# Kernel optimization log

Measured on AMD Instinct MI355X. Metric: run time of the kernel, lower is better.

Reference implementation:

```python
import jax, jax.numpy as jnp
from jax import lax
import numpy as np

D_MODEL = 1024
BATCH = 8
SEQ = 8192
DEPTH = 1

HEAD_DIM = 64
NSA_HEADS = 8
NSA_KV_HEADS = 2
NSA_GROUP = NSA_HEADS // NSA_KV_HEADS
NSA_WIDTH = NSA_HEADS * HEAD_DIM
KV_WIDTH = NSA_KV_HEADS * HEAD_DIM
N_BRANCH = 3
CMP_LEN = 32
CMP_STRIDE = 16
SEL_BLOCK = 64
SEL_TOPK = 16
WINDOW = 512
FORCE_SCORE = 1e4
POOL_WINDOWS = (2, 4, 8, 16)
POOL_GROUPS = 4
POOL_GROUP_DIM = 64
POOL_WIDTH = POOL_GROUPS * POOL_GROUP_DIM
MEM_HEADS = 4
MEM_LEN = 256
MEM_WIDTH = MEM_HEADS * HEAD_DIM
MIX_WIDTH = NSA_WIDTH + POOL_WIDTH + MEM_WIDTH
ROPE_THETA = 500000.0
ROPE_DIM = HEAD_DIM // 4
EPS = 1e-6
Q_BLOCK = 32
IN_SPLITS = (NSA_WIDTH, 6 * KV_WIDTH, NSA_HEADS * N_BRANCH, NSA_WIDTH,
             POOL_WIDTH, POOL_WIDTH, MEM_WIDTH, MEM_WIDTH)
IN_WIDTH = sum(IN_SPLITS)


def rms_norm(x, g):
    x32 = x.astype(jnp.float32)
    y = x32 * lax.rsqrt(jnp.mean(x32 * x32, axis=-1, keepdims=True) + EPS)
    return (y * g.astype(jnp.float32)).astype(x.dtype)


def partial_rope(x, pos):
    half = ROPE_DIM // 2
    inv_freq = ROPE_THETA ** (-jnp.arange(half, dtype=jnp.float32) / half)
    ang = pos.astype(jnp.float32)[:, None, :, None] * inv_freq
    cos, sin = jnp.cos(ang), jnp.sin(ang)
    x32 = x.astype(jnp.float32)
    x1, x2 = x32[..., :half], x32[..., half:ROPE_DIM]
    out = jnp.concatenate([x1 * cos - x2 * sin, x1 * sin + x2 * cos, x32[..., ROPE_DIM:]], axis=-1)
    return out.astype(x.dtype)


def masked_softmax(s, mask):
    s = jnp.where(mask, s, -jnp.inf)
    m = jnp.max(s, axis=-1, keepdims=True)
    m = jnp.where(jnp.isfinite(m), m, 0.0)
    e = jnp.where(mask, jnp.exp(s - m), 0.0)
    return e / jnp.maximum(jnp.sum(e, axis=-1, keepdims=True), jnp.finfo(jnp.float32).tiny)


def compress_blocks(kv_raw, pos_emb, w1, w2):
    S = kv_raw.shape[1]
    nc = (S - CMP_LEN) // CMP_STRIDE + 1
    idx = np.arange(nc)[:, None] * CMP_STRIDE + np.arange(CMP_LEN)[None, :]
    blocks = kv_raw[:, idx] + pos_emb[None, None, :, None, :]
    hid = jax.nn.gelu(jnp.einsum('bnlgd,lde->bgne', blocks, w1))
    return jnp.einsum('bgne,ef->bgnf', hid, w2)


def cmp_to_sel_map(nc, ns):
    c0 = np.arange(nc) * CMP_STRIDE
    c1 = c0 + CMP_LEN
    s0 = np.arange(ns) * SEL_BLOCK
    s1 = s0 + SEL_BLOCK
    ov = np.clip(np.minimum(c1[:, None], s1[None, :]) - np.maximum(c0[:, None], s0[None, :]), 0, None)
    return (ov / CMP_LEN).astype(np.float32)


def nsa_mixer(q_n, kv_n, gate_n, positions, g_q_nsa, g_k_cmp, g_k_slc, g_k_win,
              cmp_pos_k, w_cmp_k1, w_cmp_k2, cmp_pos_v, w_cmp_v1, w_cmp_v2):
    B, S, _ = q_n.shape
    G, R, hd = NSA_KV_HEADS, NSA_GROUP, HEAD_DIM
    dt = q_n.dtype
    scale = HEAD_DIM ** -0.5
    nc = (S - CMP_LEN) // CMP_STRIDE + 1
    ns = S // SEL_BLOCK
    top_n = min(SEL_TOPK, ns)

    q = q_n.reshape(B, S, NSA_HEADS, hd).transpose(0, 2, 1, 3)
    q = partial_rope(rms_norm(q, g_q_nsa), positions)
    kv = kv_n.reshape(B, S, 6, G, hd)
    kc_raw, vc_raw = kv[:, :, 0], kv[:, :, 1]
    k_s, v_s = kv[:, :, 2].transpose(0, 2, 1, 3), kv[:, :, 3].transpose(0, 2, 1, 3)
    k_w, v_w = kv[:, :, 4].transpose(0, 2, 1, 3), kv[:, :, 5].transpose(0, 2, 1, 3)

    end_idx = np.arange(nc) * CMP_STRIDE + CMP_LEN - 1
    k_c = compress_blocks(kc_raw, cmp_pos_k, w_cmp_k1, w_cmp_k2)
    k_c = partial_rope(rms_norm(k_c, g_k_cmp), positions[:, end_idx])
    v_c = compress_blocks(vc_raw, cmp_pos_v, w_cmp_v1, w_cmp_v2)

    k_s = partial_rope(rms_norm(k_s, g_k_slc), positions)
    kb = k_s.reshape(B, G, ns, SEL_BLOCK, hd)
    vb = v_s.reshape(B, G, ns, SEL_BLOCK, hd)

    k_w = partial_rope(rms_norm(k_w, g_k_win), positions)
    pad = ((0, 0), (0, 0), (WINDOW, 0), (0, 0))
    kw_pad, vw_pad = jnp.pad(k_w, pad), jnp.pad(v_w, pad)

    gates = jax.nn.sigmoid(gate_n.astype(jnp.float32)).reshape(B, S, NSA_HEADS, N_BRANCH)
    gates = gates.transpose(0, 2, 1, 3).astype(dt)

    sel_map = jnp.asarray(cmp_to_sel_map(nc, ns))
    end_idx_j = jnp.asarray(end_idx)
    blk = jnp.arange(ns)
    b_ix = jnp.arange(B)[:, None, None, None]
    g_ix = jnp.arange(G)[None, :, None, None]

    def query_block(i):
        start = i * Q_BLOCK
        t = start + jnp.arange(Q_BLOCK)
        qb = lax.dynamic_slice_in_dim(q, start, Q_BLOCK, axis=2).reshape(B, G, R, Q_BLOCK, hd)

        s_c = jnp.einsum('bgrqd,bgnd->bgrqn', qb, k_c, preferred_element_type=jnp.float32) * scale
        c_mask = end_idx_j[None, :] <= t[:, None]
        p_c = masked_softmax(s_c, c_mask)
        o_c = jnp.einsum('bgrqn,bgnd->bgrqd', p_c.astype(dt), v_c)

        imp = jnp.einsum('bgqn,nj->bgqj', jnp.sum(p_c, axis=2), sel_map)
        cur = t // SEL_BLOCK
        forced = (blk[None, :] == 0) | (blk[None, :] == cur[:, None]) | (blk[None, :] == cur[:, None] - 1)
        valid = blk[None, :] <= cur[:, None]
        imp = jnp.where(forced, FORCE_SCORE, jnp.where(valid, imp, -1.0))
        _, sel = lax.top_k(imp, top_n)
        ks_g = kb[b_ix, g_ix, sel]
        vs_g = vb[b_ix, g_ix, sel]
        s_pos = (sel[..., None] * SEL_BLOCK + jnp.arange(SEL_BLOCK)).reshape(B, G, Q_BLOCK, top_n * SEL_BLOCK)
        s_mask = (s_pos <= t[None, None, :, None])[:, :, None]
        s_s = jnp.einsum('bgrqd,bgqkld->bgrqkl', qb, ks_g, preferred_element_type=jnp.float32)
        s_s = s_s.reshape(B, G, R, Q_BLOCK, top_n * SEL_BLOCK) * scale
        p_s = masked_softmax(s_s, s_mask).reshape(B, G, R, Q_BLOCK, top_n, SEL_BLOCK)
        o_s = jnp.einsum('bgrqkl,bgqkld->bgrqd', p_s.astype(dt), vs_g)

        kw_blk = lax.dynamic_slice_in_dim(kw_pad, start, WINDOW + Q_BLOCK, axis=2)
        vw_blk = lax.dynamic_slice_in_dim(vw_pad, start, WINDOW + Q_BLOCK, axis=2)
        kpos = start - WINDOW + jnp.arange(WINDOW + Q_BLOCK)
        w_mask = (kpos[None, :] <= t[:, None]) & (kpos[None, :] > t[:, None] - WINDOW) & (kpos[None, :] >= 0)
        s_w = jnp.einsum('bgrqd,bgkd->bgrqk', qb, kw_blk, preferred_element_type=jnp.float32) * scale
        p_w = masked_softmax(s_w, w_mask)
        o_w = jnp.einsum('bgrqk,bgkd->bgrqd', p_w.astype(dt), vw_blk)

        gb = lax.dynamic_slice_in_dim(gates, start, Q_BLOCK, axis=2).reshape(B, G, R, Q_BLOCK, N_BRANCH)
        o = gb[..., 0:1] * o_c + gb[..., 1:2] * o_s + gb[..., 2:3] * o_w
        return o.reshape(B, NSA_HEADS, Q_BLOCK, hd)

    o_blocks = lax.map(query_block, jnp.arange(S // Q_BLOCK))
    return o_blocks.transpose(1, 0, 3, 2, 4).reshape(B, S, NSA_WIDTH)


def pool_mixer(v_p, w_pool, pool_scale):
    B, S, _ = v_p.shape
    v32 = v_p.reshape(B, S, POOL_GROUPS, POOL_GROUP_DIM).astype(jnp.float32)
    cs = jnp.cumsum(v32, axis=1)
    count_base = jnp.arange(1, S + 1, dtype=jnp.float32)
    pooled = []
    for g, w in enumerate(POOL_WINDOWS):
        c = cs[:, :, g]
        lower = jnp.pad(c[:, :S - w], ((0, 0), (w, 0), (0, 0)))
        cnt = jnp.minimum(count_base, float(w))[None, :, None]
        pooled.append((c - lower) / cnt - v32[:, :, g])
    pooled = jnp.stack(pooled, axis=2).astype(v_p.dtype)
    out = jnp.einsum('bsgc,gce->bsge', pooled, w_pool).reshape(B, S, POOL_WIDTH)
    return out * pool_scale


def memory_mixer(q_m, mem, g_mem, w_mem_kv, g_q_mem, g_k_mem):
    B, S, _ = q_m.shape
    M = mem.shape[1]
    scale = HEAD_DIM ** -0.5
    m_h = rms_norm(mem, g_mem)
    mkv = jnp.einsum('bmd,de->bme', m_h, w_mem_kv).reshape(B, M, 2, MEM_HEADS, HEAD_DIM)
    mk = rms_norm(mkv[:, :, 0], g_k_mem)
    mv = mkv[:, :, 1]
    mq = rms_norm(q_m.reshape(B, S, MEM_HEADS, HEAD_DIM), g_q_mem)
    s_m = jnp.einsum('bshd,bmhd->bhsm', mq, mk, preferred_element_type=jnp.float32) * scale
    p_m = jax.nn.softmax(s_m, axis=-1)
    return jnp.einsum('bhsm,bmhd->bshd', p_m.astype(q_m.dtype), mv).reshape(B, S, MEM_WIDTH)


def hybrid_layer(x, mem, positions, g_norm, w_in, g_q_nsa, g_k_cmp, g_k_slc, g_k_win,
                 cmp_pos_k, w_cmp_k1, w_cmp_k2, cmp_pos_v, w_cmp_v1, w_cmp_v2,
                 w_pool, pool_scale, g_mem, w_mem_kv, g_q_mem, g_k_mem, w_out):
    h = rms_norm(x, g_norm)
    proj = jnp.einsum('bsd,de->bse', h, w_in)
    split_at = np.cumsum(IN_SPLITS)[:-1].tolist()
    q_n, kv_n, gate_n, z_n, v_p, z_p, q_m, z_m = jnp.split(proj, split_at, axis=-1)
    o_nsa = nsa_mixer(q_n, kv_n, gate_n, positions, g_q_nsa, g_k_cmp, g_k_slc, g_k_win,
                      cmp_pos_k, w_cmp_k1, w_cmp_k2, cmp_pos_v, w_cmp_v1, w_cmp_v2)
    o_pool = pool_mixer(v_p, w_pool, pool_scale)
    o_mem = memory_mixer(q_m, mem, g_mem, w_mem_kv, g_q_mem, g_k_mem)
    y = jnp.concatenate([o_nsa * jax.nn.silu(z_n),
                         o_pool * jax.nn.silu(z_p),
                         o_mem * jax.nn.silu(z_m)], axis=-1)
    return x + jnp.einsum('bse,ed->bsd', y, w_out)


def setup_inputs(seed: int = 0) -> dict:
    key = jax.random.key(seed)
    ks = jax.random.split(key, 24)
    f32 = jnp.float32
    L = DEPTH

    def nrm(k, shape, s):
        return jax.random.normal(k, shape, f32) * s

    def gain(k, shape):
        return 1.0 + 0.01 * jax.random.normal(k, shape, f32)

    x = nrm(ks[0], (BATCH, SEQ, D_MODEL), 1.0)
    mem = nrm(ks[1], (BATCH, MEM_LEN, D_MODEL), 1.0)
    positions = (jnp.arange(SEQ, dtype=jnp.int32)[None, :]
                 + jax.random.randint(ks[2], (BATCH, 1), 0, 1024, dtype=jnp.int32))
    return {
        "x": x,
        "mem": mem,
        "positions": positions,
        "g_norm": gain(ks[3], (L, D_MODEL)),
        "w_in": nrm(ks[4], (L, D_MODEL, IN_WIDTH), D_MODEL ** -0.5),
        "g_q_nsa": gain(ks[5], (L, HEAD_DIM)),
        "g_k_cmp": gain(ks[6], (L, HEAD_DIM)),
        "g_k_slc": gain(ks[7], (L, HEAD_DIM)),
        "g_k_win": gain(ks[8], (L, HEAD_DIM)),
        "cmp_pos_k": nrm(ks[9], (L, CMP_LEN, HEAD_DIM), 0.1),
        "w_cmp_k1": nrm(ks[10], (L, CMP_LEN, HEAD_DIM, HEAD_DIM), (CMP_LEN * HEAD_DIM) ** -0.5),
        "w_cmp_k2": nrm(ks[11], (L, HEAD_DIM, HEAD_DIM), HEAD_DIM ** -0.5),
# ... rest of the reference not shown
```

## Files before the change

kernel.hip:

```cpp
#include <hip/hip_runtime.h>
#include <hip/hip_cooperative_groups.h>
#include <cstdio>
namespace cg = cooperative_groups;

#define DI __device__ __forceinline__
typedef unsigned short bf16_t;
typedef short bf16x8 __attribute__((ext_vector_type(8)));
typedef short s16x4 __attribute__((ext_vector_type(4)));
typedef float f32x4 __attribute__((ext_vector_type(4)));

#ifndef EN_POOL
#define EN_POOL 1
#endif
#ifndef EN_MEM
#define EN_MEM 1
#endif
#ifndef EN_NSA
#define EN_NSA 1
#endif
#ifndef EN_CMP
#define EN_CMP 1
#endif
#ifndef EN_SEL
#define EN_SEL 1
// ... 26 lines not shown
constexpr size_t OFF_BIASC = OFF_WPOOL + al256((size_t)4 * 64 * 64 * 2);
constexpr size_t OFF_ROPE  = OFF_BIASC + al256((size_t)128 * 4);
constexpr size_t OFF_QN    = OFF_ROPE  + al256((size_t)NTOK * 16 * 4);
constexpr size_t OFF_KCRAW = OFF_QN    + al256((size_t)NTOK * 512 * 2);
constexpr size_t OFF_VCRAW = OFF_KCRAW + al256((size_t)NTOK * 128 * 2);
constexpr size_t OFF_KS    = OFF_VCRAW + al256((size_t)NTOK * 128 * 2);
constexpr size_t OFF_VST   = OFF_KS    + al256((size_t)NTOK * 128 * 2);
constexpr size_t OFF_KW    = OFF_VST   + al256((size_t)NTOK * 128 * 2);
constexpr size_t OFF_VWT   = OFF_KW    + al256((size_t)NTOK * 128 * 2);
constexpr size_t OFF_ZS    = OFF_VWT   + al256((size_t)NTOK * 128 * 2);
constexpr size_t OFF_VP    = OFF_ZS    + al256((size_t)NTOK * 1024 * 2);
constexpr size_t OFF_QM    = OFF_VP    + al256((size_t)NTOK * 256 * 2);
constexpr size_t OFF_GATES = OFF_QM    + al256((size_t)NTOK * 256 * 2);
constexpr size_t OFF_KC    = OFF_GATES + al256((size_t)NTOK * 24 * 4);
constexpr size_t OFF_VCT   = OFF_KC    + al256((size_t)16 * NCP * 64 * 2);
constexpr size_t OFF_MK    = OFF_VCT   + al256((size_t)16 * 64 * NCP * 2);
constexpr size_t OFF_MVT   = OFF_MK    + al256((size_t)32 * MEML * 64 * 2);
constexpr size_t OFF_Y     = OFF_MVT   + al256((size_t)32 * 64 * MEML * 2);
constexpr size_t OFF_CNT   = OFF_Y     + al256((size_t)NTOK * 1024 * 2);
constexpr size_t WS_NEED   = OFF_CNT   + 256;

struct Params {
  const float* x; const float* mem; const int* pos;
  const float* g_norm; const float* w_in; const float* g_q_nsa; const float* g_k_cmp; const float* g_k_slc; const float* g_k_win;
  const float* cmp_pos_k; const float* w_cmp_k1; const float* w_cmp_k2; const float* cmp_pos_v; const float* w_cmp_v1; const float* w_cmp_v2;
  const float* w_pool; const float* pool_scale; const float* g_mem; const float* w_mem_kv; const float* g_q_mem; const float* g_k_mem; const float* w_out;
  float* out;
  unsigned char* ws;
};

DI int otid() { int t = threadIdx.x; asm volatile("" : "+v"(t)); return t; }
DI bf16_t f2bf(float f) { unsigned u = __float_as_uint(f); u += 0x7fffu + ((u >> 16) & 1u); return (bf16_t)(u >> 16); }
DI float bf2f(bf16_t h) { return __uint_as_float(((unsigned)h) << 16); }
DI unsigned pack2(float a, float b) { return (unsigned)f2bf(a) | ((unsigned)f2bf(b) << 16); }
DI f32x4 mfma16(bf16x8 a, bf16x8 b, f32x4 c) { return __builtin_amdgcn_mfma_f32_16x16x32_bf16(a, b, c, 0, 0, 0); }
DI float shx(float v, int m) { return __shfl_xor(v, m, 64); }
DI float silu_f(float z) { return z / (1.f + __expf(-z)); }
DI float sigmoid_f(float z) { return 1.f / (1.f + __expf(-z)); }
DI float gelu_tanh(float x) {
  float u = 0.7978845608028654f * (x + 0.044715f * x * x * x);
  float t = 1.f - 2.f / (__expf(2.f * u) + 1.f);
  return 0.5f * x * (1.f + t);
}
DI bf16x8 pack8(f32x4 a, f32x4 b) {
  uint4 p; p.x = pack2(a[0], a[1]); p.y = pack2(a[2], a[3]); p.z = pack2(b[0], b[1]); p.w = pack2(b[2], b[3]);
  return __builtin_bit_cast(bf16x8, p);
}
DI bf16x8 ld16(const void* p) { return *(const bf16x8*)p; }
DI bf16x8 ld8x2(const void* p0, const void* p1) {
  uint2 a = *(const uint2*)p0; uint2 b = *(const uint2*)p1;
  uint4 r; r.x = a.x; r.y = a.y; r.z = b.x; r.w = b.y;
  return __builtin_bit_cast(bf16x8, r);
}
DI void st4bf(bf16_t* dst, float a, float b, float c, float d) {
  uint2 v; v.x = pack2(a, b); v.y = pack2(c, d); *(uint2*)dst = v;
}

DI void p0_row_norm(const Params& P, int row) {
  const int lane = otid() & 63;
  const bool is_x = row < NTOK;
  const float* src = is_x ? (P.x + (size_t)row * DM) : (P.mem + (size_t)(row - NTOK) * DM);
  bf16_t* dst = is_x ? ((bf16_t*)(P.ws + OFF_XB) + (size_t)row * DM) : ((bf16_t*)(P.ws + OFF_MH) + (size_t)(row - NTOK) * DM);
  float4 v[4];
  float ss = 0.f;
#pragma unroll
  for (int u = 0; u < 4; ++u) {
    v[u] = *(const float4*)(src + lane * 4 + 256 * u);
// ... 79 lines not shown
  __syncthreads();
  if (tid == 0) ((float*)(P.ws + OFF_BIASC))[it] = red[0] + red[1] + red[2] + red[3];
  __syncthreads();
}

DI void gemm_mainloop(const bf16_t* __restrict__ A, const bf16_t* __restrict__ Bm, const int K, unsigned char* smem, f32x4 (&acc)[4][4]) {
  const int tid = otid(), lane = tid & 63, w = tid >> 6, l15 = lane & 15, lg = lane >> 4;
  const int wr = w >> 1, wc = w & 1;
  const int srow = tid >> 3, sc = tid & 7;
  uint4 ra0, ra1, ra2, ra3, rb0, rb1, rb2, rb3;
#pragma unroll
  for (int i = 0; i < 4; ++i)
#pragma unroll
    for (int j = 0; j < 4; ++j) acc[i][j] = (f32x4){0.f, 0.f, 0.f, 0.f};
  const bf16_t* ap = A + (size_t)srow * K + sc * 8;
  const bf16_t* bp = Bm + (size_t)srow * K + sc * 8;
  const int nk = K >> 6;
#define GLOAD(kt) { const bf16_t* a_ = ap + (kt) * 64; const bf16_t* b_ = bp + (kt) * 64; \
    ra0 = *(const uint4*)(a_); ra1 = *(const uint4*)(a_ + (size_t)32 * K); ra2 = *(const uint4*)(a_ + (size_t)64 * K); ra3 = *(const uint4*)(a_ + (size_t)96 * K); \
    rb0 = *(const uint4*)(b_); rb1 = *(const uint4*)(b_ + (size_t)32 * K); rb2 = *(const uint4*)(b_ + (size_t)64 * K); rb3 = *(const uint4*)(b_ + (size_t)96 * K); }
#define SWRITE(buf) { unsigned char* sa_ = smem + (buf) * 36864 + srow * 144 + sc * 16; \
    *(uint4*)(sa_) = ra0; *(uint4*)(sa_ + 32 * 144) = ra1; *(uint4*)(sa_ + 64 * 144) = ra2; *(uint4*)(sa_ + 96 * 144) = ra3; \
    *(uint4*)(sa_ + 18432) = rb0; *(uint4*)(sa_ + 18432 + 32 * 144) = rb1; *(uint4*)(sa_ + 18432 + 64 * 144) = rb2; *(uint4*)(sa_ + 18432 + 96 * 144) = rb3; }
  GLOAD(0);
  SWRITE(0);
  __syncthreads();
#pragma unroll 1
  for (int kt = 0; kt < nk; ++kt) {
    const int buf = kt & 1;
    const bool more = (kt + 1 < nk);
    if (more) GLOAD(kt + 1);
    const unsigned char* sa = smem + buf * 36864 + (64 * wr + l15) * 144 + lg * 16;
    const unsigned char* sb = smem + buf * 36864 + 18432 + (64 * wc + l15) * 144 + lg * 16;
#pragma unroll
    for (int ks = 0; ks < 2; ++ks) {
      bf16x8 af[4], bfr[4];
#pragma unroll
      for (int i = 0; i < 4; ++i) { af[i] = ld16(sa + i * 16 * 144 + ks * 64); bfr[i] = ld16(sb + i * 16 * 144 + ks * 64); }
#pragma unroll
      for (int i = 0; i < 4; ++i)
#pragma unroll
        for (int j = 0; j < 4; ++j) acc[i][j] = mfma16(af[i], bfr[j], acc[i][j]);
    }
    if (more) SWRITE(buf ^ 1);
    __syncthreads();
  }
#undef GLOAD
#undef SWRITE
}

DI void head_norm_rope(f32x4 (&acc)[4][4], const float* gain, const float* ropeT, int tok0, bool rope, float outscale) {
  const int lane = otid() & 63, l15 = lane & 15, lg = lane >> 4;
  float gn[4][4];
#pragma unroll
  for (int mt = 0; mt < 4; ++mt) { float4 g4 = *(const float4*)(gain + 16 * mt + 4 * lg); gn[mt][0] = g4.x; gn[mt][1] = g4.y; gn[mt][2] = g4.z; gn[mt][3] = g4.w; }
#pragma unroll
  for (int nt = 0; nt < 4; ++nt) {
    float ss = 0.f;
#pragma unroll
    for (int mt = 0; mt < 4; ++mt)
#pragma unroll
      for (int i = 0; i < 4; ++i) ss += acc[mt][nt][i] * acc[mt][nt][i];
    ss += shx(ss, 16); ss += shx(ss, 32);
    const float rinv = rsqrtf(ss * (1.f / 64.f) + 1e-6f);
#pragma unroll
    for (int mt = 0; mt < 4; ++mt)
#pragma unroll
      for (int i = 0; i < 4; ++i) acc[mt][nt][i] = acc[mt][nt][i] * rinv * gn[mt][i];
    if (rope) {
      const float* rt = ropeT + (size_t)(tok0 + 16 * nt + l15) * 16 + 4 * (lg & 1);
      const float4 c4 = *(const float4*)rt, s4 = *(const float4*)(rt + 8);
      const float cs[4] = {c4.x, c4.y, c4.z, c4.w}, sn[4] = {s4.x, s4.y, s4.z, s4.w};
#pragma unroll
      for (int i = 0; i < 4; ++i) {
        const float own = acc[0][nt][i];
        const float oth = shx(own, 32);
        acc[0][nt][i] = (lg < 2) ? (own * cs[i] - oth * sn[i]) : (oth * sn[i] + own * cs[i]);
// ... 5 lines not shown
      for (int i = 0; i < 4; ++i) acc[mt][nt][i] *= outscale;
  }
}

DI void store_rowmajor(const f32x4 (&acc)[4][4], bf16_t* dst, size_t ld) {
  const int lane = otid() & 63, l15 = lane & 15, lg = lane >> 4;
#pragma unroll
  for (int nt = 0; nt < 4; ++nt)
#pragma unroll
    for (int mt = 0; mt < 4; ++mt)
      st4bf(dst + (size_t)(16 * nt + l15) * ld + 16 * mt + 4 * lg, acc[mt][nt][0], acc[mt][nt][1], acc[mt][nt][2], acc[mt][nt][3]);
}
DI void store_transposed(const f32x4 (&acc)[4][4], bf16_t* dst, size_t ld) {
  const int lane = otid() & 63, l15 = lane & 15, lg = lane >> 4;
#pragma unroll
  for (int nt = 0; nt < 4; ++nt)
#pragma unroll
    for (int mt = 0; mt < 4; ++mt)
#pragma unroll
      for (int i = 0; i < 4; ++i) dst[(size_t)(16 * mt + 4 * lg + i) * ld + 16 * nt + l15] = f2bf(acc[mt][nt][i]);
}

DI void p1_inproj_item(const Params& P, int item, unsigned char* smem) {
  unsigned char* ws = P.ws;
  const int mtile = item / 23, ntile = item % 23;
  f32x4 acc[4][4];
  gemm_mainloop((const bf16_t*)(ws + OFF_WTIN) + (size_t)ntile * 128 * DM, (const bf16_t*)(ws + OFF_XB) + (size_t)mtile * 128 * DM, DM, smem, acc);
  const int w = otid() >> 6, lane = otid() & 63, l15 = lane & 15, lg = lane >> 4;
  const int ft = ntile * 2 + (w >> 1);
  const int tok0 = mtile * 128 + (w & 1) * 64;
  const int b = tok0 >> 13, s0 = tok0 & (SEQ - 1);
  const float* ropeT = (const float*)(ws + OFF_ROPE);
  if (ft < 8) {
    head_norm_rope(acc, P.g_q_nsa, ropeT, tok0, true, 0.125f);
    store_rowmajor(acc, (bf16_t*)(ws + OFF_QN) + ((size_t)(b * 8 + ft) * SEQ + s0) * 64, 64);
  } else if (ft < 20) {
    const int idx = (ft - 8) >> 1, gi = (ft - 8) & 1;
    const size_t rm = ((size_t)(b * 2 + gi) * SEQ + s0) * 64;
    const size_t tr = (size_t)(b * 2 + gi) * 64 * SEQ + s0;
    if (idx == 0) store_rowmajor(acc, (bf16_t*)(ws + OFF_KCRAW) + rm, 64);
    else if (idx == 1) store_rowmajor(acc, (bf16_t*)(ws + OFF_VCRAW) + rm, 64);
    else if (idx == 2) { head_norm_rope(acc, P.g_k_slc, ropeT, tok0, true, 1.f); store_rowmajor(acc, (bf16_t*)(ws + OFF_KS) + rm, 64); }
    else if (idx == 3) store_transposed(acc, (bf16_t*)(ws + OFF_VST) + tr, SEQ);
    else if (idx == 4) { head_norm_rope(acc, P.g_k_win, ropeT, tok0, true, 1.f); store_rowmajor(acc, (bf16_t*)(ws + OFF_KW) + rm, 64); }
    else store_transposed(acc, (bf16_t*)(ws + OFF_VWT) + tr, SEQ);
  } else if (ft < 28 || (ft >= 32 && ft < 36) || (ft >= 40 && ft < 44)) {
    const int zoff = (ft < 28) ? (ft - 20) * 64 : (ft < 36 ? 512 + (ft - 32) * 64 : 768 + (ft - 40) * 64);
#pragma unroll
    for (int mt = 0; mt < 4; ++mt)
#pragma unroll
      for (int nt = 0; nt < 4; ++nt)
#pragma unroll
        for (int i = 0; i < 4; ++i) acc[mt][nt][i] = silu_f(acc[mt][nt][i]);
    store_rowmajor(acc, (bf16_t*)(ws + OFF_ZS) + (size_t)tok0 * 1024 + zoff, 1024);
  } else if (ft < 32) {
    store_rowmajor(acc, (bf16_t*)(ws + OFF_VP) + (size_t)tok0 * 256 + (ft - 28) * 64, 256);
  } else if (ft < 40) {
    head_norm_rope(acc, P.g_q_mem, ropeT, tok0, false, 0.125f);
    store_rowmajor(acc, (bf16_t*)(ws + OFF_QM) + ((size_t)(b * 4 + (ft - 36)) * SEQ + s0) * 64, 64);
  } else if (ft == 44) {
    float* gt = (float*)(ws + OFF_GATES);
#pragma unroll
    for (int nt = 0; nt < 4; ++nt)
#pragma unroll
      for (int mt = 0; mt < 2; ++mt)
#pragma unroll
        for (int i = 0; i < 4; ++i) {
          const int f = 16 * mt + 4 * lg + i;
          if (f < 24) gt[(size_t)(tok0 + 16 * nt + l15) * 24 + f] = sigmoid_f(acc[mt][nt][i]);
        }
  }
}

DI void p1_memkv_item(const Params& P, int item, unsigned char* smem) {
  unsigned char* ws = P.ws;
  const int mtile = item >> 2, ntile = item & 3;
  f32x4 acc[4][4];
  gemm_mainloop((const bf16_t*)(ws + OFF_WTMKV) + (size_t)ntile * 128 * DM, (const bf16_t*)(ws + OFF_MH) + (size_t)mtile * 128 * DM, DM, smem, acc);
  const int w = otid() >> 6;
  const int ft = ntile * 2 + (w >> 1);
  const int tok0 = mtile * 128 + (w & 1) * 64;
  const int b = tok0 >> 8, m0 = tok0 & 255;
  if (ft < 4) {
    head_norm_rope(acc, P.g_k_mem, nullptr, 0, false, 1.f);
    store_rowmajor(acc, (bf16_t*)(ws + OFF_MK) + ((size_t)(b * 4 + ft) * MEML + m0) * 64, 64);
  } else {
    store_transposed(acc, (bf16_t*)(ws + OFF_MVT) + (size_t)(b * 4 + (ft - 4)) * 64 * MEML + m0, MEML);
  }
}

DI void p2_compress_item(const Params& P, int item) {
// ... 46 lines not shown
      a2[ft][0] *= rinv * g4.x; a2[ft][1] *= rinv * g4.y; a2[ft][2] *= rinv * g4.z; a2[ft][3] *= rinv * g4.w;
    }
    const float* rt = (const float*)(ws + OFF_ROPE) + ((size_t)b * SEQ + 16 * nc + 31) * 16 + 4 * (lg & 1);
    const float4 c4 = *(const float4*)rt, s4 = *(const float4*)(rt + 8);
    const float cs[4] = {c4.x, c4.y, c4.z, c4.w}, sn[4] = {s4.x, s4.y, s4.z, s4.w};
#pragma unroll
    for (int i = 0; i < 4; ++i) {
      const float own = a2[0][i];
      const float oth = shx(own, 32);
      a2[0][i] = (lg < 2) ? (own * cs[i] - oth * sn[i]) : (oth * sn[i] + own * cs[i]);
    }
    bf16_t* dst = (bf16_t*)(ws + OFF_KC) + ((size_t)bg * NCP + n) * 64 + 4 * lg;
    const float z = (n < 511) ? 1.f : 0.f;
#pragma unroll
    for (int ft = 0; ft < 4; ++ft) st4bf(dst + 16 * ft, a2[ft][0] * z, a2[ft][1] * z, a2[ft][2] * z, a2[ft][3] * z);
  } else {
    bf16_t* dst = (bf16_t*)(ws + OFF_VCT) + (size_t)bg * 64 * NCP + n;
    const float z = (n < 511) ? 1.f : 0.f;
#pragma unroll
    for (int ft = 0; ft < 4; ++ft)
#pragma unroll
      for (int i = 0; i < 4; ++i) dst[(size_t)(16 * ft + 4 * lg + i) * NCP] = f2bf(a2[ft][i] * z);
  }
}

enum { M_WIN = 0, M_SEL = 1, M_MEM = 2, M_CMPA = 3, M_CMPB = 4 };
constexpr int SM_IMP = 36864;
constexpr int SM_SEL = SM_IMP + 32 * 129 * 4;

template <int MODE>
DI void attn_run(const bf16_t* __restrict__ kbase, const bf16_t* __restrict__ vbase, const int vstride,
                 const int tile_begin, const int tile_end,
                 const bf16x8 (&qf)[2][2], const int (&tq)[2], const int (&tokl)[2],
                 f32x4 (&o)[2][4], float (&m)[2], float (&l)[2], unsigned char* smem) {
  if (tile_begin >= tile_end) return;
  const int tid = otid(), lane = tid & 63, l15 = lane & 15, lg = lane >> 4;
  const int srow = tid >> 3, sc = tid & 7;
  uint4 rk0, rk1, rv0 = make_uint4(0,0,0,0), rv1 = make_uint4(0,0,0,0);
  const unsigned short* selbits = (const unsigned short*)(smem + SM_SEL);
  float* imp = (float*)(smem + SM_IMP);
#define AGLOAD(t) { const bf16_t* k_ = kbase + ((size_t)((t) * 64 + srow)) * 64 + sc * 8; rk0 = *(const uint4*)(k_); rk1 = *(const uint4*)(k_ + 32 * 64); \
      if (MODE != M_CMPA) { const bf16_t* v_ = vbase + (size_t)srow * vstride + (t) * 64 + sc * 8; rv0 = *(const uint4*)(v_); rv1 = *(const uint4*)(v_ + (size_t)32 * vstride); } }
#define ASWRITE(buf) { unsigned char* d_ = smem + (buf) * 9216 + srow * 144 + sc * 16; *(uint4*)(d_) = rk0; *(uint4*)(d_ + 32 * 144) = rk1; \
      if (MODE != M_CMPA) { *(uint4*)(d_ + 18432) = rv0; *(uint4*)(d_ + 18432 + 32 * 144) = rv1; } }
  AGLOAD(tile_begin);
  ASWRITE(0);
  __syncthreads();
#pragma unroll 1
  for (int t = tile_begin; t < tile_end; ++t) {
    const int buf = (t - tile_begin) & 1;
    const bool more = (t + 1 < tile_end);
    if (more) AGLOAD(t + 1);
    const unsigned char* ck = smem + buf * 9216 + l15 * 144 + lg * 16;
    const unsigned char* cv = smem + 18432 + buf * 9216 + l15 * 144 + lg * 8;
    bool need[2] = {true, true};
    bool bit[2] = {true, true};
    if (MODE == M_SEL) {
#pragma unroll
      for (int c = 0; c < 2; ++c) {
        bit[c] = (selbits[tokl[c] * 8 + (t >> 4)] >> (t & 15)) & 1;
        need[c] = __any(bit[c]) != 0;
      }
    }
    if (need[0] || need[1]) {
      f32x4 s[2][4];
#pragma unroll
      for (int c = 0; c < 2; ++c)
#pragma unroll
        for (int kt = 0; kt < 4; ++kt) s[c][kt] = (f32x4){0.f, 0.f, 0.f, 0.f};
#pragma unroll
      for (int ks = 0; ks < 2; ++ks)
#pragma unroll
        for (int kt = 0; kt < 4; ++kt) {
          const bf16x8 a = ld16(ck + kt * 16 * 144 + ks * 64);
          s[0][kt] = mfma16(a, qf[0][ks], s[0][kt]);
          s[1][kt] = mfma16(a, qf[1][ks], s[1][kt]);
        }
      bf16x8 pf[2][2];
#pragma unroll
      for (int c = 0; c < 2; ++c) {
        const int key0 = t * 64 + 4 * lg;
        float mx = -__builtin_inff();
#pragma unroll
        for (int kt = 0; kt < 4; ++kt)
#pragma unroll
          for (int i = 0; i < 4; ++i) {
            const int kk = key0 + 16 * kt + i;
            bool ok = true;
            if (MODE == M_WIN) ok = (kk <= tq[c]) && (kk > tq[c] - 512);
            if (MODE == M_SEL) ok = bit[c] && (kk <= tq[c]);
            if (MODE == M_CMPA || MODE == M_CMPB) ok = (16 * kk + 31 <= tq[c]);
            const float sv = ok ? s[c][kt][i] : -__builtin_inff();
            s[c][kt][i] = sv;
            mx = fmaxf(mx, sv);
          }
        float msafe, scl = 1.f;
        if (MODE == M_CMPB) {
          msafe = (m[c] == -__builtin_inff()) ? 0.f : m[c];
          scl = l[c];
        } else {
          mx = fmaxf(mx, shx(mx, 16)); mx = fmaxf(mx, shx(mx, 32));
          const float mnew = fmaxf(m[c], mx);
          msafe = (mnew == -__builtin_inff()) ? 0.f : mnew;
          const float alpha = __expf(m[c] - msafe);
          m[c] = mnew;
          l[c] *= alpha;
          if (MODE != M_CMPA) {
#pragma unroll
            for (int dt = 0; dt < 4; ++dt) o[c][dt] *= alpha;
          }
        }
        float psum = 0.f;
#pragma unroll
        for (int kt = 0; kt < 4; ++kt)
#pragma unroll
          for (int i = 0; i < 4; ++i) {
            const float p = __expf(s[c][kt][i] - msafe) * scl;
            s[c][kt][i] = p;
            psum += p;
          }
        if (MODE != M_CMPB) l[c] += psum;
        if (MODE == M_CMPB) {
#pragma unroll
          for (int kt = 0; kt < 4; ++kt) {
            float pa = s[c][kt][0] + s[c][kt][1] + s[c][kt][2] + 0.5f * s[c][kt][3];
            float pb = 0.5f * s[c][kt][3];
            pa += shx(pa, 1); pa += shx(pa, 2);
            pb += shx(pb, 1); pb += shx(pb, 2);
            if ((lane & 3) == 0) {
              const int j = (key0 + 16 * kt) >> 2;
              atomicAdd(&imp[tokl[c] * 129 + j], pa);
              if (j + 1 < 128) atomicAdd(&imp[tokl[c] * 129 + j + 1], pb);
            }
          }
        }
        if (MODE != M_CMPA) {
          pf[c][0] = pack8(s[c][0], s[c][1]);
          pf[c][1] = pack8(s[c][2], s[c][3]);
        }
      }
      if (MODE != M_CMPA) {
#pragma unroll
        for (int ks2 = 0; ks2 < 2; ++ks2)
#pragma unroll
          for (int dt = 0; dt < 4; ++dt) {
            const unsigned char* vp = cv + dt * 16 * 144 + ks2 * 64;
            const bf16x8 a = ld8x2(vp, vp + 32);
            o[0][dt] = mfma16(a, pf[0][ks2], o[0][dt]);
            o[1][dt] = mfma16(a, pf[1][ks2], o[1][dt]);
          }
      }
    }
    if (more) ASWRITE(buf ^ 1);
    __syncthreads();
  }
// ... 44 lines not shown
      for (int q = 0; q < 16; ++q) cnt += (key[q] >= cnd) ? 1 : 0;
      cnt += __shfl_xor(cnt, 1, 64); cnt += __shfl_xor(cnt, 2, 64); cnt += __shfl_xor(cnt, 4, 64);
      if (cnt >= 13) T = cnd;
    }
    int cgt = 0, ceq = 0;
#pragma unroll
    for (int q = 0; q < 16; ++q) { cgt += (key[q] > T) ? 1 : 0; ceq += (key[q] == T) ? 1 : 0; }
    int gt_tot = cgt;
    gt_tot += __shfl_xor(gt_tot, 1, 64); gt_tot += __shfl_xor(gt_tot, 2, 64); gt_tot += __shfl_xor(gt_tot, 4, 64);
    int pre = 0;
#pragma unroll
    for (int k = 0; k < 8; ++k) { const int v = __shfl(ceq, (lane & ~7) | k, 64); if (k < sub) pre += v; }
    const int quota = 13 - gt_tot;
#pragma unroll
    for (int q = 0; q < 16; ++q) {
      if (key[q] > T) bits |= 1u << q;
      else if (key[q] == T && T != 0u) { if (pre < quota) bits |= 1u << q; ++pre; }
    }
    if (sub == 0) bits |= 1u;
    if ((cur >> 4) == sub) bits |= 1u << (cur & 15);
    if (((cur - 1) >> 4) == sub) bits |= 1u << ((cur - 1) & 15);
  }
  selbits[tok * 8 + sub] = (unsigned short)bits;
}

DI void p3_nsa_item(const Params& P, int item, unsigned char* smem) {
  unsigned char* ws = P.ws;
  const int bg = item & 15, qt = 255 - (item >> 4);
  const int b = bg >> 1, gi = bg & 1, t0 = qt * 32, cur = qt >> 1;
  const int tid = otid(), lane = tid & 63, w = tid >> 6, l15 = lane & 15, lg = lane >> 4;
  int tokl[2], tq[2];
  bf16x8 qf[2][2];
  float gt[3][2];
  const int head = 4 * gi + (l15 & 3);
#pragma unroll
  for (int c = 0; c < 2; ++c) {
    tokl[c] = 8 * w + 4 * c + (l15 >> 2);
    tq[c] = t0 + tokl[c];
    const bf16_t* qp = (const bf16_t*)(ws + OFF_QN) + ((size_t)(b * 8 + head) * SEQ + tq[c]) * 64 + 8 * lg;
    qf[c][0] = ld16(qp); qf[c][1] = ld16(qp + 32);
    const float* gp = (const float*)(ws + OFF_GATES) + (size_t)(b * SEQ + tq[c]) * 24 + head * 3;
    gt[0][c] = gp[0]; gt[1][c] = gp[1]; gt[2][c] = gp[2];
  }
  f32x4 ot[2][4], o[2][4];
  float m[2], l[2];
#pragma unroll
  for (int c = 0; c < 2; ++c)
#pragma unroll
    for (int dt = 0; dt < 4; ++dt) ot[c][dt] = (f32x4){0.f, 0.f, 0.f, 0.f};
  float* imp = (float*)(smem + SM_IMP);
  for (int i = tid; i < 32 * 129; i += 256) imp[i] = 0.f;
  const bf16_t* kc = (const bf16_t*)(ws + OFF_KC) + (size_t)bg * NCP * 64;
  const bf16_t* vct = (const bf16_t*)(ws + OFF_VCT) + (size_t)bg * 64 * NCP;
  const int ctiles = (qt >> 5) + 1;
#if EN_CMP
  attn_reset(o, m, l);
  attn_run<M_CMPA>(kc, vct, NCP, 0, ctiles, qf, tq, tokl, o, m, l, smem);
#pragma unroll
  for (int c = 0; c < 2; ++c) { float lt = l[c]; lt += shx(lt, 16); lt += shx(lt, 32); l[c] = 1.f / fmaxf(lt, 1.17549435e-38f); }
  attn_run<M_CMPB>(kc, vct, NCP, 0, ctiles, qf, tq, tokl, o, m, l, smem);
#pragma unroll
  for (int c = 0; c < 2; ++c)
#pragma unroll
    for (int dt = 0; dt < 4; ++dt) ot[c][dt] += o[c][dt] * gt[0][c];
#else
  __syncthreads();
#endif
  topk_select(smem, cur);
  __syncthreads();
#if EN_SEL
  attn_reset(o, m, l);
  attn_run<M_SEL>((const bf16_t*)(ws + OFF_KS) + (size_t)bg * SEQ * 64, (const bf16_t*)(ws + OFF_VST) + (size_t)bg * 64 * SEQ, SEQ,
                  0, cur + 1, qf, tq, tokl, o, m, l, smem);
  attn_accum(ot, o, l, gt[1]);
#endif
#if EN_WIN
  attn_reset(o, m, l);
  attn_run<M_WIN>((const bf16_t*)(ws + OFF_KW) + (size_t)bg * SEQ * 64, (const bf16_t*)(ws + OFF_VWT) + (size_t)bg * 64 * SEQ, SEQ,
                  (t0 >= 511) ? ((t0 - 511) >> 6) : 0, cur + 1, qf, tq, tokl, o, m, l, smem);
  attn_accum(ot, o, l, gt[2]);
#endif
#pragma unroll
  for (int c = 0; c < 2; ++c) {
    const size_t off = (size_t)(b * SEQ + tq[c]) * 1024 + head * 64 + 4 * lg;
    const bf16_t* zp = (const bf16_t*)(ws + OFF_ZS) + off;
    bf16_t* yp = (bf16_t*)(ws + OFF_Y) + off;
#pragma unroll
    for (int dt = 0; dt < 4; ++dt) {
      const uint2 zz = *(const uint2*)(zp + 16 * dt);
      st4bf(yp + 16 * dt, ot[c][dt][0] * bf2f((bf16_t)(zz.x & 0xffff)), ot[c][dt][1] * bf2f((bf16_t)(zz.x >> 16)),
            ot[c][dt][2] * bf2f((bf16_t)(zz.y & 0xffff)), ot[c][dt][3] * bf2f((bf16_t)(zz.y >> 16)));
    }
  }
}

DI void p3_mem_item(const Params& P, int item, unsigned char* smem) {
  unsigned char* ws = P.ws;
  const int bh = item >> 6, qt = item & 63;
  const int b = bh >> 2, h = bh & 3, t0 = qt * 128;
  const int tid = otid(), lane = tid & 63, w = tid >> 6, l15 = lane & 15, lg = lane >> 4;
  int tokl[2], tq[2];
  bf16x8 qf[2][2];
#pragma unroll
  for (int c = 0; c < 2; ++c) {
    tokl[c] = 0;
    tq[c] = t0 + 32 * w + 16 * c + l15;
    const bf16_t* qp = (const bf16_t*)(ws + OFF_QM) + ((size_t)bh * SEQ + tq[c]) * 64 + 8 * lg;
    qf[c][0] = ld16(qp); qf[c][1] = ld16(qp + 32);
  }
  f32x4 o[2][4];
  float m[2], l[2];
  attn_reset(o, m, l);
  attn_run<M_MEM>((const bf16_t*)(ws + OFF_MK) + (size_t)bh * MEML * 64, (const bf16_t*)(ws + OFF_MVT) + (size_t)bh * 64 * MEML, MEML,
                  0, 4, qf, tq, tokl, o, m, l, smem);
#pragma unroll
  for (int c = 0; c < 2; ++c) {
    float lt = l[c]; lt += shx(lt, 16); lt += shx(lt, 32);
    const float f = 1.f / fmaxf(lt, 1.17549435e-38f);
    const size_t off = (size_t)(b * SEQ + tq[c]) * 1024 + 768 + h * 64 + 4 * lg;
    const bf16_t* zp = (const bf16_t*)(ws + OFF_ZS) + off;
    bf16_t* yp = (bf16_t*)(ws + OFF_Y) + off;
#pragma unroll
    for (int dt = 0; dt < 4; ++dt) {
      const uint2 zz = *(const uint2*)(zp + 16 * dt);
      st4bf(yp + 16 * dt, o[c][dt][0] * f * bf2f((bf16_t)(zz.x & 0xffff)), o[c][dt][1] * f * bf2f((bf16_t)(zz.x >> 16)),
            o[c][dt][2] * f * bf2f((bf16_t)(zz.y & 0xffff)), o[c][dt][3] * f * bf2f((bf16_t)(zz.y >> 16)));
    }
  }
}

DI void p3_pool_item(const Params& P, int item, unsigned char* smem) {
  unsigned char* ws = P.ws;
  const int tok0 = item * 64, s0 = tok0 & (SEQ - 1);
  const int tid = otid(), lane = tid & 63, w = tid >> 6, l15 = lane & 15, lg = lane >> 4;
  const bf16_t* vp = (const bf16_t*)(ws + OFF_VP);
  for (int q = tid; q < 79 * 32; q += 256) {
    const int r = q >> 5, cch = q & 31;
    const int s = s0 - 15 + r;
    uint4 v = make_uint4(0, 0, 0, 0);
    if (s >= 0) v = *(const uint4*)(vp + (size_t)(tok0 - 15 + r) * 256 + cch * 8);
    *(uint4*)(smem + r * 528 + cch * 16) = v;
  }
  __syncthreads();
  const int rown = 15 + 16 * w + l15;
  const int s = s0 + 16 * w + l15;
  const int tok = tok0 + 16 * w + l15;
#pragma unroll
// ... 48 lines not shown
  for (int q = otid(); q < 64 * per_row; q += 256) {
    const int r = q / per_row, cch = q % per_row;
    *(uint4*)(y + (size_t)(tok0 + r) * 1024 + col0 + cch * 8) = make_uint4(0, 0, 0, 0);
  }
}

DI void p4_outproj_item(const Params& P, int item, unsigned char* smem) {
  unsigned char* ws = P.ws;
  const int mtile = item >> 3, ntile = item & 7;
  f32x4 acc[4][4];
  gemm_mainloop((const bf16_t*)(ws + OFF_WTOUT) + (size_t)ntile * 128 * DM, (const bf16_t*)(ws + OFF_Y) + (size_t)mtile * 128 * DM, DM, smem, acc);
  const int w = otid() >> 6, lane = otid() & 63, l15 = lane & 15, lg = lane >> 4;
  const int f0 = ntile * 128 + (w >> 1) * 64 + 4 * lg;
  const int tok0 = mtile * 128 + (w & 1) * 64 + l15;
#pragma unroll
  for (int nt = 0; nt < 4; ++nt)
#pragma unroll
    for (int mt = 0; mt < 4; ++mt) {
      const size_t off = (size_t)(tok0 + 16 * nt) * DM + f0 + 16 * mt;
      const float4 xv = *(const float4*)(P.x + off);
      float4 r; r.x = xv.x + acc[mt][nt][0]; r.y = xv.y + acc[mt][nt][1]; r.z = xv.z + acc[mt][nt][2]; r.w = xv.w + acc[mt][nt][3];
      *(float4*)(P.out + off) = r;
    }
}

__global__ void __launch_bounds__(256, 2) fwd_megakernel(Params P) {
  cg::grid_group grid = cg::this_grid();
  __shared__ __attribute__((aligned(16))) unsigned char smem[73728];
  __shared__ int s_item;
  const int tid = threadIdx.x;
  const int nblk = gridDim.x;
  int* counter = (int*)(P.ws + OFF_CNT);

  if (blockIdx.x == 0 && tid == 0) *counter = 0;
  {
    constexpr int NROWIT = (NTOK + NMEMTOK) / 4;
    constexpr int TOTAL0 = NROWIT + P0_NT + 128;
    for (int it = blockIdx.x; it < TOTAL0; it += nblk) {
      if (it < P0_NT) p0_transpose_item(P, it, smem);
      else if (it < P0_NT + 128) p0_bias_item(P, it - P0_NT, smem);
      else p0_row_norm(P, (it - P0_NT - 128) * 4 + (tid >> 6));
    }
  }
  grid.sync();
  {
    constexpr int NIN = 512 * 23;
    for (int it = blockIdx.x; it < NIN + 64; it += nblk) {
      if (it < NIN) p1_inproj_item(P, it, smem);
      else p1_memkv_item(P, it - NIN, smem);
    }
  }
  grid.sync();
#if EN_NSA && EN_CMP
  for (int it = blockIdx.x; it < 256; it += nblk) p2_compress_item(P, it);
#endif
  grid.sync();
  {
    constexpr int N_NSA = 4096, N_MEM = 2048, N_POOL = 1024;
    for (;;) {
      __syncthreads();
      if (tid == 0) s_item = atomicAdd(counter, 1);
      __syncthreads();
      const int it = s_item;
      if (it >= N_NSA + N_MEM + N_POOL) break;
      if (it < N_NSA) {
#if EN_NSA
        p3_nsa_item(P, it, smem);
#else
        { const int bg = it & 15, qt = it >> 4; const int tok0 = (bg >> 1) * SEQ + qt * 32; if ((bg & 1) == 0 && (qt & 1) == 0) p3_zero_y(P, tok0, 0, 512); }
#endif
      } else if (it < N_NSA + N_MEM) {
#if EN_MEM
        p3_mem_item(P, it - N_NSA, smem);
#else
        { const int i2 = it - N_NSA; if ((i2 & 1) == 0 && ((i2 >> 6) & 3) == 0) { const int tok0 = (i2 >> 8) * SEQ + (i2 & 63) * 128; p3_zero_y(P, tok0, 768, 256); p3_zero_y(P, tok0 + 64, 768, 256);} }
#endif
      } else {
#if EN_POOL
        p3_pool_item(P, it - N_NSA - N_MEM, smem);
#else
        p3_zero_y(P, (it - N_NSA - N_MEM) * 64, 512, 256);
#endif
      }
    }
  }
  grid.sync();
  for (int it = blockIdx.x; it < 4096; it += nblk) p4_outproj_item(P, it, smem);
}

extern "C" void kernel_launch(void* const* d_in, const int* in_sizes, int n_in,
                              void* d_out, int out_size, void* d_ws, size_t ws_size,
                              hipStream_t stream) {
  static int grid_blocks = 0;
  if (!grid_blocks) {
    int dev = 0, cus = 0, per_cu = 0;
    (void)hipGetDevice(&dev);
    (void)hipDeviceGetAttribute(&cus, hipDeviceAttributeMultiprocessorCount, dev);
    (void)hipOccupancyMaxActiveBlocksPerMultiprocessor(&per_cu, fwd_megakernel, 256, 0);
    if (per_cu > 2) per_cu = 2;
    if (per_cu < 1) per_cu = 1;
    grid_blocks = cus * per_cu;
  }
  if (ws_size < WS_NEED) { fprintf(stderr, "workspace too small: %zu < %zu\n", ws_size, (size_t)WS_NEED); return; }
  Params p{};
  p.x = (const float*)d_in[0]; p.mem = (const float*)d_in[1]; p.pos = (const int*)d_in[2];
  p.g_norm = (const float*)d_in[3]; p.w_in = (const float*)d_in[4]; p.g_q_nsa = (const float*)d_in[5];
  p.g_k_cmp = (const float*)d_in[6]; p.g_k_slc = (const float*)d_in[7]; p.g_k_win = (const float*)d_in[8];
  p.cmp_pos_k = (const float*)d_in[9]; p.w_cmp_k1 = (const float*)d_in[10]; p.w_cmp_k2 = (const float*)d_in[11];
  p.cmp_pos_v = (const float*)d_in[12]; p.w_cmp_v1 = (const float*)d_in[13]; p.w_cmp_v2 = (const float*)d_in[14];
  p.w_pool = (const float*)d_in[15]; p.pool_scale = (const float*)d_in[16]; p.g_mem = (const float*)d_in[17];
  p.w_mem_kv = (const float*)d_in[18]; p.g_q_mem = (const float*)d_in[19]; p.g_k_mem = (const float*)d_in[20];
  p.w_out = (const float*)d_in[21];
  p.out = (float*)d_out;
  p.ws = (unsigned char*)d_ws;
  void* args[] = {&p};
  hipError_t e = hipLaunchCooperativeKernel((void*)fwd_megakernel, dim3(grid_blocks), dim3(256), args, 0, stream);
  if (e != hipSuccess) fprintf(stderr, "cooperative launch failed: %s (grid %d)\n", hipGetErrorString(e), grid_blocks);
}
```

Before: 2.997 ms.

## Use exp2 softmax with lazy rescale, skip interior masks, hw bf16 pack, interleave GEMM stores

Result: faster. 2.614 ms (-12.8%).

```diff
diff --git a/kernel.hip b/kernel.hip
--- a/kernel.hip
+++ b/kernel.hip
@@ -82,7 +82,10 @@
 DI int otid() { int t = threadIdx.x; asm volatile("" : "+v"(t)); return t; }
 DI bf16_t f2bf(float f) { unsigned u = __float_as_uint(f); u += 0x7fffu + ((u >> 16) & 1u); return (bf16_t)(u >> 16); }
 DI float bf2f(bf16_t h) { return __uint_as_float(((unsigned)h) << 16); }
-DI unsigned pack2(float a, float b) { return (unsigned)f2bf(a) | ((unsigned)f2bf(b) << 16); }
+typedef __bf16 hwbf2 __attribute__((ext_vector_type(2)));
+typedef float f32x2 __attribute__((ext_vector_type(2)));
+DI unsigned pack2(float a, float b) { f32x2 v = {a, b}; hwbf2 r = __builtin_convertvector(v, hwbf2); return __builtin_bit_cast(unsigned, r); }
+DI float ex2(float x) { return __builtin_amdgcn_exp2f(x); }
 DI f32x4 mfma16(bf16x8 a, bf16x8 b, f32x4 c) { return __builtin_amdgcn_mfma_f32_16x16x32_bf16(a, b, c, 0, 0, 0); }
 DI float shx(float v, int m) { return __shfl_xor(v, m, 64); }
 DI float silu_f(float z) { return z / (1.f + __expf(-z)); }
@@ -228,17 +231,27 @@
     if (more) GLOAD(kt + 1);
     const unsigned char* sa = smem + buf * 36864 + (64 * wr + l15) * 144 + lg * 16;
     const unsigned char* sb = smem + buf * 36864 + 18432 + (64 * wc + l15) * 144 + lg * 16;
-#pragma unroll
-    for (int ks = 0; ks < 2; ++ks) {
+    {
       bf16x8 af[4], bfr[4];
 #pragma unroll
-      for (int i = 0; i < 4; ++i) { af[i] = ld16(sa + i * 16 * 144 + ks * 64); bfr[i] = ld16(sb + i * 16 * 144 + ks * 64); }
+      for (int i = 0; i < 4; ++i) { af[i] = ld16(sa + i * 16 * 144); bfr[i] = ld16(sb + i * 16 * 144); }
 #pragma unroll
       for (int i = 0; i < 4; ++i)
 #pragma unroll
         for (int j = 0; j < 4; ++j) acc[i][j] = mfma16(af[i], bfr[j], acc[i][j]);
     }
-    if (more) SWRITE(buf ^ 1);
+    {
+      bf16x8 af[4], bfr[4];
+#pragma unroll
+      for (int i = 0; i < 4; ++i) { af[i] = ld16(sa + i * 16 * 144 + 64); bfr[i] = ld16(sb + i * 16 * 144 + 64); }
+      __builtin_amdgcn_sched_barrier(0);
+      if (more) SWRITE(buf ^ 1);
+      __builtin_amdgcn_sched_barrier(0);
+#pragma unroll
+      for (int i = 0; i < 4; ++i)
+#pragma unroll
+        for (int j = 0; j < 4; ++j) acc[i][j] = mfma16(af[i], bfr[j], acc[i][j]);
+    }
     __syncthreads();
   }
 #undef GLOAD
@@ -310,7 +323,7 @@
   const int b = tok0 >> 13, s0 = tok0 & (SEQ - 1);
   const float* ropeT = (const float*)(ws + OFF_ROPE);
   if (ft < 8) {
-    head_norm_rope(acc, P.g_q_nsa, ropeT, tok0, true, 0.125f);
+    head_norm_rope(acc, P.g_q_nsa, ropeT, tok0, true, 0.18033688011112042f);
     store_rowmajor(acc, (bf16_t*)(ws + OFF_QN) + ((size_t)(b * 8 + ft) * SEQ + s0) * 64, 64);
   } else if (ft < 20) {
     const int idx = (ft - 8) >> 1, gi = (ft - 8) & 1;
@@ -334,7 +347,7 @@
   } else if (ft < 32) {
     store_rowmajor(acc, (bf16_t*)(ws + OFF_VP) + (size_t)tok0 * 256 + (ft - 28) * 64, 256);
   } else if (ft < 40) {
-    head_norm_rope(acc, P.g_q_mem, ropeT, tok0, false, 0.125f);
+    head_norm_rope(acc, P.g_q_mem, ropeT, tok0, false, 0.18033688011112042f);
     store_rowmajor(acc, (bf16_t*)(ws + OFF_QM) + ((size_t)(b * 4 + (ft - 36)) * SEQ + s0) * 64, 64);
   } else if (ft == 44) {
     float* gt = (float*)(ws + OFF_GATES);
@@ -447,7 +460,7 @@
 DI void attn_run(const bf16_t* __restrict__ kbase, const bf16_t* __restrict__ vbase, const int vstride,
                  const int tile_begin, const int tile_end,
                  const bf16x8 (&qf)[2][2], const int (&tq)[2], const int (&tokl)[2],
-                 f32x4 (&o)[2][4], float (&m)[2], float (&l)[2], unsigned char* smem) {
+                 f32x4 (&o)[2][4], float (&m)[2], float (&l)[2], unsigned char* smem, const int tmin) {
   if (tile_begin >= tile_end) return;
   const int tid = otid(), lane = tid & 63, l15 = lane & 15, lg = lane >> 4;
   const int srow = tid >> 3, sc = tid & 7;
@@ -468,16 +481,14 @@
     if (more) AGLOAD(t + 1);
     const unsigned char* ck = smem + buf * 9216 + l15 * 144 + lg * 16;
     const unsigned char* cv = smem + 18432 + buf * 9216 + l15 * 144 + lg * 8;
-    bool need[2] = {true, true};
     bool bit[2] = {true, true};
+    bool need = true;
     if (MODE == M_SEL) {
 #pragma unroll
-      for (int c = 0; c < 2; ++c) {
-        bit[c] = (selbits[tokl[c] * 8 + (t >> 4)] >> (t & 15)) & 1;
-        need[c] = __any(bit[c]) != 0;
-      }
-    }
-    if (need[0] || need[1]) {
+      for (int c = 0; c < 2; ++c) bit[c] = (selbits[tokl[c] * 8 + (t >> 4)] >> (t & 15)) & 1;
+      need = __any(bit[0] || bit[1]) != 0;
+    }
+    if (need) {
       f32x4 s[2][4];
 #pragma unroll
       for (int c = 0; c < 2; ++c)
@@ -491,51 +502,66 @@
           s[0][kt] = mfma16(a, qf[0][ks], s[0][kt]);
           s[1][kt] = mfma16(a, qf[1][ks], s[1][kt]);
         }
+      bool needmask = false;
+      if (MODE == M_WIN) needmask = (t * 64 + 63 > tmin) || (t * 64 <= tmin + 7 - 512);
+      if (MODE == M_SEL) needmask = (t * 64 + 63 > tmin);
+      if (MODE == M_CMPA || MODE == M_CMPB) needmask = (16 * (t * 64 + 63) + 31 > tmin);
+      if (needmask) {
+        const int key0 = t * 64 + 4 * lg;
+#pragma unroll
+        for (int c = 0; c < 2; ++c)
+#pragma unroll
+          for (int kt = 0; kt < 4; ++kt)
+#pragma unroll
+            for (int i = 0; i < 4; ++i) {
+              const int kk = key0 + 16 * kt + i;
+              bool ok = true;
+              if (MODE == M_WIN) ok = (kk <= tq[c]) && (kk > tq[c] - 512);
+              if (MODE == M_SEL) ok = (kk <= tq[c]);
+              if (MODE == M_CMPA || MODE == M_CMPB) ok = (16 * kk + 31 <= tq[c]);
+              s[c][kt][i] = ok ? s[c][kt][i] : -__builtin_inff();
+            }
+      }
       bf16x8 pf[2][2];
 #pragma unroll
       for (int c = 0; c < 2; ++c) {
-        const int key0 = t * 64 + 4 * lg;
-        float mx = -__builtin_inff();
-#pragma unroll
-        for (int kt = 0; kt < 4; ++kt)
-#pragma unroll
-          for (int i = 0; i < 4; ++i) {
-            const int kk = key0 + 16 * kt + i;
-            bool ok = true;
-            if (MODE == M_WIN) ok = (kk <= tq[c]) && (kk > tq[c] - 512);
-            if (MODE == M_SEL) ok = bit[c] && (kk <= tq[c]);
-            if (MODE == M_CMPA || MODE == M_CMPB) ok = (16 * kk + 31 <= tq[c]);
-            const float sv = ok ? s[c][kt][i] : -__builtin_inff();
-            s[c][kt][i] = sv;
-            mx = fmaxf(mx, sv);
-          }
-        float msafe, scl = 1.f;
+        float msub, scl = 1.f;
         if (MODE == M_CMPB) {
-          msafe = (m[c] == -__builtin_inff()) ? 0.f : m[c];
+          msub = (m[c] == -__builtin_inff()) ? 0.f : m[c];
           scl = l[c];
         } else {
-          mx = fmaxf(mx, shx(mx, 16)); mx = fmaxf(mx, shx(mx, 32));
-          const float mnew = fmaxf(m[c], mx);
-          msafe = (mnew == -__builtin_inff()) ? 0.f : mnew;
-          const float alpha = __expf(m[c] - msafe);
-          m[c] = mnew;
-          l[c] *= alpha;
-          if (MODE != M_CMPA) {
-#pragma unroll
-            for (int dt = 0; dt < 4; ++dt) o[c][dt] *= alpha;
+          float mx = fmaxf(fmaxf(s[c][0][0], s[c][0][1]), fmaxf(s[c][0][2], s[c][0][3]));
+#pragma unroll
+          for (int kt = 1; kt < 4; ++kt) mx = fmaxf(mx, fmaxf(fmaxf(s[c][kt][0], s[c][kt][1]), fmaxf(s[c][kt][2], s[c][kt][3])));
+          if (MODE == M_SEL) mx = bit[c] ? mx : -__builtin_inff();
+          if (__any(mx > m[c] + 8.f)) {
+            mx = fmaxf(mx, shx(mx, 16)); mx = fmaxf(mx, shx(mx, 32));
+            const float mnew = fmaxf(m[c], mx);
+            const float ms = (mnew == -__builtin_inff()) ? 0.f : mnew;
+            const float alpha = ex2(m[c] - ms);
+            m[c] = mnew;
+            l[c] *= alpha;
+            if (MODE != M_CMPA) {
+#pragma unroll
+              for (int dt = 0; dt < 4; ++dt) o[c][dt] *= alpha;
+            }
           }
+          msub = (m[c] == -__builtin_inff()) ? 0.f : m[c];
+          if (MODE == M_SEL) msub = bit[c] ? msub : __builtin_inff();
         }
         float psum = 0.f;
 #pragma unroll
         for (int kt = 0; kt < 4; ++kt)
 #pragma unroll
           for (int i = 0; i < 4; ++i) {
-            const float p = __expf(s[c][kt][i] - msafe) * scl;
+            float p = ex2(s[c][kt][i] - msub);
+            if (MODE == M_CMPB) p *= scl;
             s[c][kt][i] = p;
             psum += p;
           }
         if (MODE != M_CMPB) l[c] += psum;
         if (MODE == M_CMPB) {
+          const int key0 = t * 64 + 4 * lg;
 #pragma unroll
           for (int kt = 0; kt < 4; ++kt) {
             float pa = s[c][kt][0] + s[c][kt][1] + s[c][kt][2] + 0.5f * s[c][kt][3];
@@ -646,6 +672,7 @@
   int tokl[2], tq[2];
   bf16x8 qf[2][2];
   float gt[3][2];
+  const int tmin = __builtin_amdgcn_readfirstlane(t0 + 8 * w);
   const int head = 4 * gi + (l15 & 3);
 #pragma unroll
   for (int c = 0; c < 2; ++c) {
@@ -669,10 +696,10 @@
   const int ctiles = (qt >> 5) + 1;
 #if EN_CMP
   attn_reset(o, m, l);
-  attn_run<M_CMPA>(kc, vct, NCP, 0, ctiles, qf, tq, tokl, o, m, l, smem);
+  attn_run<M_CMPA>(kc, vct, NCP, 0, ctiles, qf, tq, tokl, o, m, l, smem, tmin);
 #pragma unroll
   for (int c = 0; c < 2; ++c) { float lt = l[c]; lt += shx(lt, 16); lt += shx(lt, 32); l[c] = 1.f / fmaxf(lt, 1.17549435e-38f); }
-  attn_run<M_CMPB>(kc, vct, NCP, 0, ctiles, qf, tq, tokl, o, m, l, smem);
+  attn_run<M_CMPB>(kc, vct, NCP, 0, ctiles, qf, tq, tokl, o, m, l, smem, tmin);
 #pragma unroll
   for (int c = 0; c < 2; ++c)
 #pragma unroll
@@ -685,13 +712,13 @@
 #if EN_SEL
   attn_reset(o, m, l);
   attn_run<M_SEL>((const bf16_t*)(ws + OFF_KS) + (size_t)bg * SEQ * 64, (const bf16_t*)(ws + OFF_VST) + (size_t)bg * 64 * SEQ, SEQ,
-                  0, cur + 1, qf, tq, tokl, o, m, l, smem);
+                  0, cur + 1, qf, tq, tokl, o, m, l, smem, tmin);
   attn_accum(ot, o, l, gt[1]);
 #endif
 #if EN_WIN
   attn_reset(o, m, l);
   attn_run<M_WIN>((const bf16_t*)(ws + OFF_KW) + (size_t)bg * SEQ * 64, (const bf16_t*)(ws + OFF_VWT) + (size_t)bg * 64 * SEQ, SEQ,
-                  (t0 >= 511) ? ((t0 - 511) >> 6) : 0, cur + 1, qf, tq, tokl, o, m, l, smem);
+                  (t0 >= 511) ? ((t0 - 511) >> 6) : 0, cur + 1, qf, tq, tokl, o, m, l, smem, tmin);
   attn_accum(ot, o, l, gt[2]);
 #endif
 #pragma unroll
@@ -715,6 +742,7 @@
   const int tid = otid(), lane = tid & 63, w = tid >> 6, l15 = lane & 15, lg = lane >> 4;
   int tokl[2], tq[2];
   bf16x8 qf[2][2];
+  const int tmin = 0;
 #pragma unroll
   for (int c = 0; c < 2; ++c) {
     tokl[c] = 0;
@@ -726,7 +754,7 @@
   float m[2], l[2];
   attn_reset(o, m, l);
   attn_run<M_MEM>((const bf16_t*)(ws + OFF_MK) + (size_t)bh * MEML * 64, (const bf16_t*)(ws + OFF_MVT) + (size_t)bh * 64 * MEML, MEML,
-                  0, 4, qf, tq, tokl, o, m, l, smem);
+                  0, 4, qf, tq, tokl, o, m, l, smem, tmin);
 #pragma unroll
   for (int c = 0; c < 2; ++c) {
     float lt = l[c]; lt += shx(lt, 16); lt += shx(lt, 32);
@@ -841,7 +869,7 @@
   const int nblk = gridDim.x;
   int* counter = (int*)(P.ws + OFF_CNT);
 
-  if (blockIdx.x == 0 && tid == 0) *counter = 0;
+  if (blockIdx.x == 0 && tid == 0) { counter[0] = 0; counter[1] = 0; }
   {
     constexpr int NROWIT = (NTOK + NMEMTOK) / 4;
     constexpr int TOTAL0 = NROWIT + P0_NT + 128;
@@ -852,7 +880,16 @@
     }
   }
   grid.sync();
-  {
+#ifndef DUP_P1
+#define DUP_P1 1
+#endif
+#ifndef DUP_P3
+#define DUP_P3 1
+#endif
+#ifndef DUP_P4
+#define DUP_P4 1
+#endif
+  for (int rep = 0; rep < DUP_P1; ++rep) {
     constexpr int NIN = 512 * 23;
     for (int it = blockIdx.x; it < NIN + 64; it += nblk) {
       if (it < NIN) p1_inproj_item(P, it, smem);
@@ -864,7 +901,8 @@
   for (int it = blockIdx.x; it < 256; it += nblk) p2_compress_item(P, it);
 #endif
   grid.sync();
-  {
+  for (int rep = 0; rep < DUP_P3; ++rep) {
+    if (rep) { grid.sync(); counter += 1; }
     constexpr int N_NSA = 4096, N_MEM = 2048, N_POOL = 1024;
     for (;;) {
       __syncthreads();
@@ -894,6 +932,7 @@
     }
   }
   grid.sync();
+  for (int rep = 0; rep < DUP_P4; ++rep)
   for (int it = blockIdx.x; it < 4096; it += nblk) p4_outproj_item(P, it, smem);
 }
 
```
